# Kernel tuning notes

Measured on AMD Instinct MI355X. Metric: run time of the kernel, lower is better.

## Reference

```python
"""Two-layer hybrid decoder trunk (interleaved + parallel token mixers).

Layer 0 (even): macaron half-SwiGLU -> [multi-scale causal pooling mixer || chunked causal
spatial-gating mixer] as parallel head groups of one combined projection -> half-SwiGLU.
Layer 1 (odd):  macaron half-SwiGLU -> S5 complex-diagonal MIMO SSM (associative scan) + GLU
-> half-SwiGLU.
Every sub-layer: RMSNorm -> adaLN shift/scale from c -> f -> RMSNorm -> gated residual add.

Inputs:  x (BATCH, SEQ, D_MODEL) float32, c (BATCH, D_MODEL) float32, plus weights.
Output:  (BATCH, SEQ, D_MODEL).
"""
import math
import jax, jax.numpy as jnp
from jax import lax

D_MODEL = 1024
BATCH = 8
SEQ = 2048
DEPTH = 2

F32 = jnp.float32
EPS = 1e-6
N_SUB = 3
D_FF = ((8 * D_MODEL // 3 + 127) // 128) * 128
FFN_RES_WEIGHT = 0.5
D_MIX = D_MODEL
POOL_WINDOWS = (2, 4, 8, 16)
N_POOL = len(POOL_WINDOWS)
POOL_WIDTH = D_MIX // 2
POOL_GD = POOL_WIDTH // N_POOL
SGU_WIDTH = D_MIX // 2
SGU_HEADS = 4
SGU_HD = SGU_WIDTH // SGU_HEADS
CHUNK = 128
SSM_WIDTH = D_MIX
SSM_GROUP = 16
SSM_GROUPS = SSM_WIDTH // SSM_GROUP
SSM_STATE = 64
DT_MIN = 1e-3
DT_MAX = 1e-1
N_EVEN = (DEPTH + 1) // 2
N_ODD = DEPTH // 2


def rmsnorm(x, g):
    xf = x.astype(F32)
    y = xf * lax.rsqrt(jnp.mean(xf * xf, axis=-1, keepdims=True) + EPS)
    return (y * g.astype(F32)).astype(x.dtype)


def sublayer(x, fn, mod_k, g_pre, g_post, res_weight):
    shift, scale, gate = mod_k[:, 0, None, :], mod_k[:, 1, None, :], mod_k[:, 2, None, :]
    h = rmsnorm(x, g_pre) * (1.0 + scale) + shift
    y = rmsnorm(fn(h), g_post)
    return x + res_weight * gate * y


def swiglu(h, w_in, w_out):
    a, b = jnp.split(h @ w_in, 2, axis=-1)
    return (jax.nn.silu(a) * b) @ w_out


def pool_mixer(a, w_group, ch_scale):
    s_len = a.shape[1]
    cs = jnp.cumsum(a.astype(F32), axis=1)
    pos = jnp.arange(1, s_len + 1, dtype=F32)[None, :, None]
    diffs = []
    for g, w in enumerate(POOL_WINDOWS):
        sl = slice(g * POOL_GD, (g + 1) * POOL_GD)
        c_g = cs[..., sl]
        lagged = jnp.pad(c_g, ((0, 0), (w, 0), (0, 0)))[:, :s_len]
        mean = (c_g - lagged) / jnp.minimum(pos, float(w))
        diffs.append(mean - a[..., sl].astype(F32))
    d = jnp.stack(diffs, axis=2).astype(a.dtype)
    y = jnp.einsum('bsgi,gio->bsgo', d, w_group)
    return y.reshape(a.shape) * ch_scale


def sgu_mixer(z, ln_g, ln_b, w_s, b_s):
    u, v = jnp.split(z, 2, axis=-1)
    bsz, s_len, _ = u.shape
    vf = v.astype(F32).reshape(bsz, s_len, SGU_HEADS, SGU_HD)
    mu = jnp.mean(vf, axis=-1, keepdims=True)
    var = jnp.mean(jnp.square(vf - mu), axis=-1, keepdims=True)
    vn = ((vf - mu) * lax.rsqrt(var + EPS)).reshape(bsz, s_len, SGU_WIDTH) * ln_g + ln_b
    vn = vn.astype(u.dtype).reshape(bsz, s_len // CHUNK, CHUNK, SGU_HEADS, SGU_HD)
    causal = jnp.tril(jnp.ones((CHUNK, CHUNK), dtype=bool))
    w = jnp.where(causal[None], w_s, 0.0)
    s = jnp.einsum('hts,bcshd->bcthd', w, vn) + b_s.T[None, None, :, :, None]
    return u * s.reshape(bsz, s_len, SGU_WIDTH)


def s5_mixer(u, lam_re, lam_im, b_re, b_im, c_re, c_im, d_skip, log_dt, w_glu):
    bsz, s_len, _ = u.shape
    lam = lax.complex(lam_re.astype(F32), lam_im.astype(F32))
    dt = jnp.exp(log_dt.astype(F32))[:, None]
    lam_bar = jnp.exp(lam * dt)
    bmat = lax.complex(b_re.astype(F32), b_im.astype(F32))
    b_bar = ((lam_bar - 1.0) / lam)[..., None] * bmat
    cmat = lax.complex(c_re.astype(F32), c_im.astype(F32))
    uf = u.astype(F32)
    ug = uf.reshape(bsz, s_len, SSM_GROUPS, SSM_GROUP).astype(jnp.complex64)
    bu = jnp.einsum('gpn,bsgn->bsgp', b_bar, ug)
    a_seq = jnp.broadcast_to(lam_bar, (1, s_len) + lam_bar.shape)

    def combine(left, right):
        a_l, x_l = left
        a_r, x_r = right
        return a_r * a_l, a_r * x_l + x_r

    _, states = lax.associative_scan(combine, (a_seq, bu), axis=1)
    y = jnp.einsum('gnp,bsgp->bsgn', cmat, states).real.reshape(bsz, s_len, SSM_WIDTH)
    y = y + d_skip.astype(F32) * uf
    g = jax.nn.gelu(y).astype(u.dtype)
    a, b = jnp.split(g @ w_glu, 2, axis=-1)
    return a * jax.nn.sigmoid(b)


def setup_inputs(seed: int = 0) -> dict:
    key = jax.random.key(seed)
    ks = iter(jax.random.split(key, 32))

    def nrm(shape, scale):
        return jax.random.normal(next(ks), shape, F32) * scale

    D = D_MODEL
    x = nrm((BATCH, SEQ, D), 1.0)
    c = nrm((BATCH, D), 1.0)
    ada_w = nrm((DEPTH, D, N_SUB * 3 * D), 0.5 * D ** -0.5)
    ada_b = nrm((DEPTH, N_SUB * 3 * D), 0.02)
    norm_pre = 1.0 + nrm((DEPTH, N_SUB, D), 0.02)
    norm_post = 1.0 + nrm((DEPTH, N_SUB, D), 0.02)
    ffn_w_in = nrm((DEPTH, 2, D, 2 * D_FF), D ** -0.5)
    ffn_w_out = nrm((DEPTH, 2, D_FF, D), D_FF ** -0.5)
    ab_w_in = nrm((N_EVEN, D, POOL_WIDTH + 2 * SGU_WIDTH), D ** -0.5)
    pool_w = nrm((N_EVEN, N_POOL, POOL_GD, POOL_GD), POOL_GD ** -0.5)
    pool_scale = 1.0 + nrm((N_EVEN, POOL_WIDTH), 0.1)
    sgu_ln_g = 1.0 + nrm((N_EVEN, SGU_WIDTH), 0.02)
    sgu_ln_b = nrm((N_EVEN, SGU_WIDTH), 0.02)
    sgu_w = nrm((N_EVEN, SGU_HEADS, CHUNK, CHUNK), 0.5 * CHUNK ** -0.5)
    sgu_b = 1.0 + nrm((N_EVEN, SGU_HEADS, CHUNK), 0.02)
    ab_w_out = nrm((N_EVEN, POOL_WIDTH + SGU_WIDTH, D), (POOL_WIDTH + SGU_WIDTH) ** -0.5)
    ssm_w_in = nrm((N_ODD, D, SSM_WIDTH), D ** -0.5)
    n_idx = jnp.arange(SSM_STATE, dtype=F32)
    ssm_lam_re = -0.5 + nrm((N_ODD, SSM_GROUPS, SSM_STATE), 0.01)
    ssm_lam_im = jnp.pi * n_idx + nrm((N_ODD, SSM_GROUPS, SSM_STATE), 0.01)
    ssm_b_re = nrm((N_ODD, SSM_GROUPS, SSM_STATE, SSM_GROUP), (2 * SSM_GROUP) ** -0.5)
    ssm_b_im = nrm((N_ODD, SSM_GROUPS, SSM_STATE, SSM_GROUP), (2 * SSM_GROUP) ** -0.5)
    ssm_c_re = nrm((N_ODD, SSM_GROUPS, SSM_GROUP, SSM_STATE), SSM_STATE ** -0.5)
    ssm_c_im = nrm((N_ODD, SSM_GROUPS, SSM_GROUP, SSM_STATE), SSM_STATE ** -0.5)
    ssm_d = nrm((N_ODD, SSM_WIDTH), 1.0)
    ssm_log_dt = jax.random.uniform(next(ks), (N_ODD, SSM_GROUPS), F32,
                                    math.log(DT_MIN), math.log(DT_MAX))
    ssm_w_glu = nrm((N_ODD, SSM_WIDTH, 2 * D), SSM_WIDTH ** -0.5)
    return {'x': x, 'c': c, 'ada_w': ada_w, 'ada_b': ada_b,
            'norm_pre': norm_pre, 'norm_post': norm_post,
            'ffn_w_in': ffn_w_in, 'ffn_w_out': ffn_w_out,
            'ab_w_in': ab_w_in, 'pool_w': pool_w, 'pool_scale': pool_scale,
            'sgu_ln_g': sgu_ln_g, 'sgu_ln_b': sgu_ln_b, 'sgu_w': sgu_w, 'sgu_b': sgu_b,
            'ab_w_out': ab_w_out, 'ssm_w_in': ssm_w_in,
            'ssm_lam_re': ssm_lam_re, 'ssm_lam_im': ssm_lam_im,
            'ssm_b_re': ssm_b_re, 'ssm_b_im': ssm_b_im,
            'ssm_c_re': ssm_c_re, 'ssm_c_im': ssm_c_im,
            'ssm_d': ssm_d, 'ssm_log_dt': ssm_log_dt, 'ssm_w_glu': ssm_w_glu}


def reference(x, c, ada_w, ada_b, norm_pre, norm_post, ffn_w_in, ffn_w_out,
              ab_w_in, pool_w, pool_scale, sgu_ln_g, sgu_ln_b, sgu_w, sgu_b, ab_w_out,
              ssm_w_in, ssm_lam_re, ssm_lam_im, ssm_b_re, ssm_b_im, ssm_c_re, ssm_c_im,
              ssm_d, ssm_log_dt, ssm_w_glu):
    cond = jax.nn.silu(c)
    for l in range(DEPTH):
        mod = (cond @ ada_w[l] + ada_b[l]).reshape(-1, N_SUB, 3, D_MODEL)
        i = l // 2

        x = sublayer(x, lambda h: swiglu(h, ffn_w_in[l, 0], ffn_w_out[l, 0]),
                     mod[:, 0], norm_pre[l, 0], norm_post[l, 0], FFN_RES_WEIGHT)

        if l % 2 == 0:
            def mix(h):
                z = h @ ab_w_in[i]
                y_a = pool_mixer(z[..., :POOL_WIDTH], pool_w[i], pool_scale[i])
                y_b = sgu_mixer(jax.nn.gelu(z[..., POOL_WIDTH:]), sgu_ln_g[i], sgu_ln_b[i],
                                sgu_w[i], sgu_b[i])
                return jnp.concatenate([y_a, y_b], axis=-1) @ ab_w_out[i]
        else:
            def mix(h):
                return s5_mixer(h @ ssm_w_in[i], ssm_lam_re[i], ssm_lam_im[i],
                                ssm_b_re[i], ssm_b_im[i], ssm_c_re[i], ssm_c_im[i],
                                ssm_d[i], ssm_log_dt[i], ssm_w_glu[i])
        x = sublayer(x, mix, mod[:, 1], norm_pre[l, 1], norm_post[l, 1], 1.0)

        x = sublayer(x, lambda h: swiglu(h, ffn_w_in[l, 1], ffn_w_out[l, 1]),
                     mod[:, 2], norm_pre[l, 2], norm_post[l, 2], FFN_RES_WEIGHT)
    return x
```

## Files before the change

kernel.hip:

```cpp
#include <hip/hip_runtime.h>
#include <hip/hip_cooperative_groups.h>
#include <cstdio>
#include <cstdint>
namespace cg = cooperative_groups;
namespace pg8 {
#define PG8_LAS __attribute__((address_space(3)))
typedef unsigned short bf16_t;
typedef short bf16x8 __attribute__((ext_vector_type(8)));
typedef float f32x4 __attribute__((ext_vector_type(4)));
typedef unsigned u32x4 __attribute__((ext_vector_type(4)));
constexpr int BM = 256, BK = 64, HALF = 128, HTB = HALF * BK * 2  , STAGE_BYTES = 8 * HTB, NXCD = 8, WGM = 8;

__host__ __device__ __forceinline__ int lds_byte(int r, int c) { const int st = (r >> 4) * 2 + (c >> 5), rr = r & 15, cc = c & 31, ob = rr * 64 + cc * 2; return st * 1024 + (ob ^ (((ob >> 9) & 1) << 5)); }
__host__ __device__ __forceinline__ void stage_rc(int b, int& R, int& C) { const int st = b / 1024, sb = b % 1024, swz = sb ^ (((sb >> 9) & 1) << 5); R = (st >> 1) * 16 + swz / 64; C = (st & 1) * 32 + (swz % 64) / 2; }
__host__ __device__ __forceinline__ int perm32(int rho) { const int n = rho >> 4, i = rho & 15; return 8 * (i >> 2) + 4 * n + (i & 3); }

struct Unit { int pm, pn; };
struct Gemm { const bf16_t* A; const bf16_t* Bt; int M, N, K; };

struct StaticOrder {
    int nM, nN, nwg, G, c;
    __host__ __device__ void init(int M, int N, int G_, int c_) { nM = M / BM; nN = N / BM; nwg = nM * nN; G = G_; c = c_; }
    __host__ __device__ bool next(int i, Unit& u) const {
        const long L = (long)i * G + c; if (L >= nwg) return false;
// ... 133 lines not shown
#define XB_XCNT(j)  (256  + 64 * (j))
#define XB_XSUB(j)  (1280 + 64 * (j))
#define XB_XGEN(j)  (2304 + 64 * (j))
#define XB_TOP      3328
#define XB_TOPGEN   3392
#define XCD_BAR_WORDS 3456
#define XB_SPIN_CAP (1u << 18)

__device__ __forceinline__ unsigned xb_ld(unsigned* p)              { return __hip_atomic_load(p, __ATOMIC_RELAXED, __HIP_MEMORY_SCOPE_AGENT); }
__device__ __forceinline__ unsigned xb_add(unsigned* p, unsigned v) { return __hip_atomic_fetch_add(p, v, __ATOMIC_RELAXED, __HIP_MEMORY_SCOPE_AGENT); }
__device__ __forceinline__ unsigned xb_xcc_id() { return (unsigned)__builtin_amdgcn_s_getreg((3 << 11) | 20) & 0xFu; }
#define XB_SPIN(cond, bar) do { unsigned _sp = 0; while (cond) { __builtin_amdgcn_s_sleep(1); \
    if ((++_sp & 255u) == 0u) { if (xb_ld(&(bar)[XB_TMO])) break; if (_sp > XB_SPIN_CAP) { atomicAdd(&(bar)[XB_TMO], 1u); break; } } } } while (0)

struct XcdBarrier {
    unsigned* bar; unsigned x;
    volatile LAS unsigned* st;
};

__device__ __forceinline__ XcdBarrier xcd_barrier_post(unsigned* bar, volatile LAS unsigned* st) {
    XcdBarrier b; b.bar = bar; b.x = xb_xcc_id(); b.st = st;
    if (threadIdx.x == 0) (void)xb_add(&bar[XB_XCNT(b.x)], 1u);
    return b;
}
__device__ __forceinline__ void xcd_barrier_complete(unsigned* bar, unsigned x, unsigned& nloc, unsigned& nx) {
    const unsigned G = gridDim.x * gridDim.y * gridDim.z;
    unsigned sum, cnt, mine, sp = 0u;
    for (;;) {
        sum = 0u; cnt = 0u; mine = 0u;
#pragma unroll
        for (unsigned j = 0; j < 16; ++j) { const unsigned c = xb_ld(&bar[XB_XCNT(j)]); sum += c; cnt += (c > 0u) ? 1u : 0u; mine = (j == x) ? c : mine; }
        if (sum == G) break;
        __builtin_amdgcn_s_sleep(1);
        if ((++sp & 255u) == 0u) { if (xb_ld(&bar[XB_TMO])) break; if (sp > XB_SPIN_CAP) { atomicAdd(&bar[XB_TMO], 1u); break; } }
    }
    nloc = mine > 0u ? mine : 1u; nx = cnt > 0u ? cnt : 1u;
}

__device__ __forceinline__ void xcd_barrier(const XcdBarrier& b) {
    asm volatile("s_waitcnt vmcnt(0)" ::: "memory");
    __syncthreads();
    if (threadIdx.x == 0) {
        unsigned* bar = b.bar;
        __builtin_amdgcn_s_waitcnt(0);
        unsigned nloc = b.st[0], nx = b.st[1];
        if (nloc == 0u) { xcd_barrier_complete(bar, b.x, nloc, nx); b.st[0] = nloc; b.st[1] = nx; }
        const unsigned old = xb_add(&bar[XB_XSUB(b.x)], 1u);
        const unsigned gen = old / nloc;
        if (old + 1u == (gen + 1u) * nloc) {
            __builtin_amdgcn_fence(__ATOMIC_RELEASE, "agent");
            asm volatile("s_waitcnt vmcnt(0)" ::: "memory");
            const unsigned og = xb_add(&bar[XB_TOP], 1u);
            const unsigned tg = og / nx;
            if (og + 1u == (tg + 1u) * nx) xb_add(&bar[XB_TOPGEN], 1u);
            else XB_SPIN(xb_ld(&bar[XB_TOPGEN]) == tg, bar);
            __builtin_amdgcn_fence(__ATOMIC_ACQUIRE, "agent");
            xb_add(&bar[XB_XGEN(b.x)], 1u);
            asm volatile("s_waitcnt vmcnt(0)" ::: "memory");
        } else {
            XB_SPIN(xb_ld(&bar[XB_XGEN(b.x)]) == gen, bar);
            __builtin_amdgcn_fence(__ATOMIC_ACQUIRE, "agent");
            asm volatile("s_waitcnt vmcnt(0)" ::: "memory");
        }
    }
    __syncthreads();
}


#ifndef MK_PER_PHASE
#define MK_PER_PHASE 0
#endif
#define PROBE_MASK 0u
#define PROBE_N 0
#define PROBE_SYNC 0

constexpr int T_ = 16384, D_ = 1024, DFF = 2816, SEQ = 2048;
constexpr float EPS = 1e-6f;
constexpr size_t MiB = 1u << 20;
constexpr size_t WS_MOD = 0, WS_BAR = 768 * 1024, WS_LAML = 1 * MiB, WS_MW = 2 * MiB, WS_V = 14 * MiB, WS_WIN = 18 * MiB, WS_WOUT = 62 * MiB, WS_ABIN = 84 * MiB,
                 WS_ABOUT = 87 * MiB, WS_SSMIN = 89 * MiB, WS_GLU = 91 * MiB, WS_SMALL = 95 * MiB, WS_H = 96 * MiB, WS_F = 128 * MiB, WS_ACT = 160 * MiB,
                 WS_XB = 248 * MiB, WS_END = 280 * MiB;
constexpr size_t WS_Z = WS_ACT, WS_YCAT = WS_ACT + 48 * MiB;
constexpr size_t WS_U = WS_ACT, WS_YI = WS_ACT + 32 * MiB, WS_XS = WS_ACT + 64 * MiB, WS_G = WS_H, WS_SST = WS_F;
constexpr int LDS_BYTES = 135168;
constexpr int NPH = 24;

struct Args { const float* in[26]; float* out; unsigned char* ws; int ph_lo, ph_hi; };

__device__ __forceinline__ float dpp_f(float v, const int ctrl) { return v; }
#define DPP_ADD(v, ctrl) ((v) + __builtin_bit_cast(float, __builtin_amdgcn_update_dpp(0, __builtin_bit_cast(int, (v)), (ctrl), 0xf, 0xf, true)))
__device__ __forceinline__ float wave_sum(float v) {
    v = DPP_ADD(v, 0xB1);
    v = DPP_ADD(v, 0x4E);
    v = DPP_ADD(v, 0x141);
    v = DPP_ADD(v, 0x140);
    const int iv = __builtin_bit_cast(int, v);
    return (__builtin_bit_cast(float, __builtin_amdgcn_readlane(iv, 0)) + __builtin_bit_cast(float, __builtin_amdgcn_readlane(iv, 16))) +
           (__builtin_bit_cast(float, __builtin_amdgcn_readlane(iv, 32)) + __builtin_bit_cast(float, __builtin_amdgcn_readlane(iv, 48)));
}
__device__ __forceinline__ float bf2f(unsigned b) { return __uint_as_float(b << 16); }
__device__ __forceinline__ unsigned f2bf(float f) { unsigned u = __float_as_uint(f); return (u + 0x7fffu + ((u >> 16) & 1u)) >> 16; }
__device__ __forceinline__ f32x4 ld4bf(const bf16_t* p) { const u32x2 v = *(const u32x2*)p; f32x4 r; r.x = __uint_as_float(v.x << 16); r.y = __uint_as_float(v.x & 0xffff0000u); r.z = __uint_as_float(v.y << 16); r.w = __uint_as_float(v.y & 0xffff0000u); return r; }
__device__ __forceinline__ void st4bf(bf16_t* p, f32x4 v) { u32x2 w; w.x = cvt_pk_bf16(v.x, v.y); w.y = cvt_pk_bf16(v.z, v.w); *(u32x2*)p = w; }
__device__ __forceinline__ float gelu_tanh(float x) { const float t = 1.5957691216f * (x + 0.044715f * x * x * x); return x * __builtin_amdgcn_rcpf(1.0f + __expf(-t)); }

template <int MODE> struct EpiGated {
    static constexpr bool PERM = true, AFTER_DRAIN = false;
    bf16_t* O; int ldc;
    __device__ __forceinline__ void operator()(const f32x4 (&acc)[2][2][4][2], const pg8::Unit& u, int wr, int wc, int fr, int fq) const {
        const int row0 = u.pm * 256 + wr * 64 + fr, col0 = u.pn * 128 + wc * 32 + 8 * fq;
#pragma unroll
        for (int ai = 0; ai < 2; ++ai)
#pragma unroll
            for (int m = 0; m < 4; ++m) {
                bf16_t* rowp = O + (size_t)(row0 + ai * 128 + m * 16) * ldc + col0;
                float v[8];
#pragma unroll
                for (int n = 0; n < 2; ++n)
#pragma unroll
                    for (int i = 0; i < 4; ++i) { const float a = acc[ai][0][m][n][i], b = acc[ai][1][m][n][i];
                        v[n * 4 + i] = (MODE == 0) ? a * b * __builtin_amdgcn_rcpf(1.0f + __expf(-a)) : a * __builtin_amdgcn_rcpf(1.0f + __expf(-b)); }
                u32x4 w; w.x = cvt_pk_bf16(v[0], v[1]); w.y = cvt_pk_bf16(v[2], v[3]); w.z = cvt_pk_bf16(v[4], v[5]); w.w = cvt_pk_bf16(v[6], v[7]);
                *(u32x4*)rowp = w;
            }
    }
};
struct EpiPlain {
    static constexpr bool PERM = true, AFTER_DRAIN = false;
    bf16_t* O; int ldc; int gelu_from;
    __device__ __forceinline__ void operator()(const f32x4 (&acc)[2][2][4][2], const pg8::Unit& u, int wr, int wc, int fr, int fq) const {
        const int row0 = u.pm * 256 + wr * 64 + fr, col0 = u.pn * 256 + wc * 32 + 8 * fq; const bool gl = u.pn >= gelu_from;
#pragma unroll
        for (int ai = 0; ai < 2; ++ai)
#pragma unroll
            for (int m = 0; m < 4; ++m) {
                bf16_t* rowp = O + (size_t)(row0 + ai * 128 + m * 16) * ldc + col0;
#pragma unroll
                for (int bj = 0; bj < 2; ++bj) { f32x4 v0 = acc[ai][bj][m][0], v1 = acc[ai][bj][m][1];
                    if (gl) {
#pragma unroll
                        for (int i = 0; i < 4; ++i) { v0[i] = gelu_tanh(v0[i]); v1[i] = gelu_tanh(v1[i]); } }
                    u32x4 w; w.x = cvt_pk_bf16(v0[0], v0[1]); w.y = cvt_pk_bf16(v0[2], v0[3]); w.z = cvt_pk_bf16(v1[0], v1[1]); w.w = cvt_pk_bf16(v1[2], v1[3]);
                    *(u32x4*)(rowp + bj * 128) = w; }
            }
    }
};

struct TItem { const float* src; bf16_t* dst; int N, K; };
__device__ __forceinline__ TItem t_decode(const Args& a, unsigned char* ws, int r) {
    constexpr int I_IN = 16 * 176, I_OUT = 44 * 32, I_ABIN = 16 * 48, I_SQ = 16 * 32;
    const float* W; bf16_t* WT; int K, N, mode = 0;
    if (r < 4 * I_IN) { const int w = r / I_IN; r -= w * I_IN; W = a.in[6] + (size_t)w * 1024 * 5632; K = 1024; N = 5632; WT = (bf16_t*)(ws + WS_WIN) + (size_t)w * 5632 * 1024; mode = 1; }
    else if ((r -= 4 * I_IN) < 4 * I_OUT) { const int w = r / I_OUT; r -= w * I_OUT; W = a.in[7] + (size_t)w * 2816 * 1024; K = 2816; N = 1024; WT = (bf16_t*)(ws + WS_WOUT) + (size_t)w * 1024 * 2816; }
    else if ((r -= 4 * I_OUT) < I_ABIN) { W = a.in[8]; K = 1024; N = 1536; WT = (bf16_t*)(ws + WS_ABIN); }
    else if ((r -= I_ABIN) < I_SQ) { W = a.in[15]; K = 1024; N = 1024; WT = (bf16_t*)(ws + WS_ABOUT); }
    else if ((r -= I_SQ) < I_SQ) { W = a.in[16]; K = 1024; N = 1024; WT = (bf16_t*)(ws + WS_SSMIN); }
    else { r -= I_SQ; W = a.in[25]; K = 1024; N = 2048; WT = (bf16_t*)(ws + WS_GLU); mode = 1; }
    const int nblk = N / 32, kb = r / nblk, nb = r % nblk, k0 = 64 * kb, n0 = 32 * nb;
    int r0 = n0;
    if (mode) { const int half = N >> 1, hf = (n0 >= half) ? 1 : 0, j = n0 - hf * half; r0 = (j >> 7) * 256 + hf * 128 + (j & 127); }
    TItem t; t.src = W + (size_t)k0 * N + n0; t.dst = WT + (size_t)r0 * K + k0; t.N = N; t.K = K; return t;
}
__device__ __forceinline__ int t_remap(const int set, const int d) {
    if (set == 0) return d < 2816 ? d : 11264 + (d - 2816);
    if (set == 1) return d < 2816 ? 2816 + d : (d < 4224 ? 11264 + 1408 + (d - 2816) : 16896 + (d - 4224));
    if (set == 2) return d < 2816 ? 5632 + d : (d < 4224 ? 11264 + 2816 + (d - 2816) : 18176 + (d - 4224));
    return d < 2816 ? 8448 + d : 11264 + 4224 + (d - 2816);
// ... 195 lines not shown
            for (int m = 0; m < 2; ++m) Af[m] = *(const LAS bf16x8*)(As + (32 * wr + 16 * m + fr) * 272 + kk * 64 + fq * 16);
#pragma unroll
            for (int n = 0; n < 4; ++n) { const bf16x8 Bf = *(const LAS bf16x8*)(Bs + (64 * wc + 16 * n + fr) * 272 + kk * 64 + fq * 16);
#pragma unroll
                for (int m = 0; m < 2; ++m) acc[m][n] = __builtin_amdgcn_mfma_f32_16x16x32_bf16(Bf, Af[m], acc[m][n], 0, 0, 0); } }
#pragma unroll
        for (int m = 0; m < 2; ++m) { const int row = 32 * wr + 16 * m + fr;
#pragma unroll
            for (int n = 0; n < 4; ++n) { const int col = 64 * wc + 16 * n + 4 * fq;
                if (unit < 4) { const f32x4 sc = *(const f32x4*)(pool_scale + unit * 128 + col); st4bf(ycat + (size_t)(row0 + row) * 1024 + unit * 128 + col, acc[m][n] * sc); }
                else { const int hh = unit - 4; const f32x4 uu = ld4bf(z + (size_t)(row0 + row) * 1536 + 512 + hh * 128 + col); const float bs = sgu_b[hh * 128 + row];
                    st4bf(ycat + (size_t)(row0 + row) * 1024 + 512 + hh * 128 + col, uu * (acc[m][n] + bs)); } } }
    }
}

__device__ __forceinline__ void s1_phase(const int tidv, const bf16_t* u, const bf16_t* Wm, float* Sst, LAS unsigned char* L) {
    const int tid = tidv, lane = tid & 63, wave = __builtin_amdgcn_readfirstlane(tid >> 6), fr = lane & 15, fq = lane >> 4;
    for (int it = blockIdx.x; it < 256; it += gridDim.x) {
        const int g = it >> 2, cb = it & 3, colw = cb * 256 + wave * 32;
        bf16x8 Bf[2][8];
#pragma unroll
        for (int nt = 0; nt < 2; ++nt)
#pragma unroll
            for (int kk = 0; kk < 8; ++kk) { const int col = colw + nt * 16 + fr; Bf[nt][kk] = *(const bf16x8*)(u + ((size_t)col * 16 + 2 * kk + (fq >> 1)) * 1024 + g * 16 + (fq & 1) * 8); }
        __syncthreads();
#pragma unroll
        for (int e = 0; e < 8; ++e) { const int idx = tid + e * 512, r = idx >> 5, c = idx & 31; *(LAS u32x4*)(L + r * 528 + c * 16) = *(const u32x4*)(Wm + ((size_t)g * 128 + r) * 256 + c * 8); }
        __syncthreads();
        f32x4 acc[8][2];
#pragma unroll
        for (int mt = 0; mt < 8; ++mt) { acc[mt][0] = (f32x4){0.f, 0.f, 0.f, 0.f}; acc[mt][1] = (f32x4){0.f, 0.f, 0.f, 0.f}; }
#pragma unroll
        for (int mt = 0; mt < 8; ++mt)
#pragma unroll
            for (int kk = 0; kk < 8; ++kk) { const bf16x8 Af = *(const LAS bf16x8*)(L + (mt * 16 + fr) * 528 + kk * 64 + fq * 16);
                acc[mt][0] = __builtin_amdgcn_mfma_f32_16x16x32_bf16(Af, Bf[0][kk], acc[mt][0], 0, 0, 0);
                acc[mt][1] = __builtin_amdgcn_mfma_f32_16x16x32_bf16(Af, Bf[1][kk], acc[mt][1], 0, 0, 0); }
#pragma unroll
        for (int mt = 0; mt < 8; ++mt)
#pragma unroll
            for (int nt = 0; nt < 2; ++nt) { const int col = colw + nt * 16 + fr; *(f32x4*)(Sst + ((size_t)col * 64 + g) * 128 + mt * 16 + fq * 4) = acc[mt][nt]; }
    }
}
__device__ __forceinline__ void s2_phase(const int tidv, const float* Sst, const float* lamL, bf16_t* Xs) {
    if (tidv < 128) for (int gt = blockIdx.x * 128 + tidv; gt < 32768; gt += gridDim.x * 128) {
        const int b = gt >> 12, gp = gt & 4095; const float lr = lamL[gp * 2], li = lamL[gp * 2 + 1]; float xr = 0.f, xi = 0.f;
        for (int cb = 0; cb < 4; ++cb) { f32x2 sv[32];
#pragma unroll
            for (int c = 0; c < 32; ++c) sv[c] = *(const f32x2*)(Sst + ((size_t)(b * 128 + cb * 32 + c) * 4096 + gp) * 2);
#pragma unroll
            for (int c = 0; c < 32; ++c) { const size_t idx = ((size_t)(b * 128 + cb * 32 + c) * 4096 + gp) * 2; *(unsigned*)(Xs + idx) = cvt_pk_bf16(xr, xi);
                const float nr = lr * xr - li * xi + sv[c].x, ni = lr * xi + li * xr + sv[c].y; xr = nr; xi = ni; } }
    }
}
template <int HF> __device__ __forceinline__ void s3_half(const int tid, const int fr, const int fq, const int g, const int colw, const bf16_t* MV, const bf16x8 (&Bu)[2][8], const bf16x8 (&Bx)[2][4], bf16_t* gout, LAS unsigned char* L) {
    __syncthreads();
#pragma unroll
    for (int eb = 0; eb < 3; ++eb) {
#pragma unroll
        for (int e = 0; e < 4; ++e) { const int idx = tid + (eb * 4 + e) * 512, r = idx / 48, c = idx % 48; *(LAS u32x4*)(L + r * 784 + c * 16) = *(const u32x4*)(MV + ((size_t)g * 256 + HF * 128 + r) * 384 + c * 8); }
        asm volatile("" ::: "memory"); }
    __syncthreads();
#pragma unroll
    for (int mg = 0; mg < 2; ++mg) {
        f32x4 acc[4][2];
#pragma unroll
        for (int mt = 0; mt < 4; ++mt) { acc[mt][0] = (f32x4){0.f, 0.f, 0.f, 0.f}; acc[mt][1] = (f32x4){0.f, 0.f, 0.f, 0.f}; }
#pragma unroll
        for (int mt = 0; mt < 4; ++mt) {
#pragma unroll
            for (int kk = 0; kk < 12; ++kk) { if (kk < 8 && kk > ((HF * 8 + mg * 4 + mt) >> 1)) continue;
                const bf16x8 Af = *(const LAS bf16x8*)(L + ((mg * 4 + mt) * 16 + fr) * 784 + kk * 64 + fq * 16);
                if (kk < 8) { acc[mt][0] = __builtin_amdgcn_mfma_f32_16x16x32_bf16(Af, Bu[0][kk < 8 ? kk : 0], acc[mt][0], 0, 0, 0); acc[mt][1] = __builtin_amdgcn_mfma_f32_16x16x32_bf16(Af, Bu[1][kk < 8 ? kk : 0], acc[mt][1], 0, 0, 0); }
                else { acc[mt][0] = __builtin_amdgcn_mfma_f32_16x16x32_bf16(Af, Bx[0][kk >= 8 ? kk - 8 : 0], acc[mt][0], 0, 0, 0); acc[mt][1] = __builtin_amdgcn_mfma_f32_16x16x32_bf16(Af, Bx[1][kk >= 8 ? kk - 8 : 0], acc[mt][1], 0, 0, 0); } } }
#pragma unroll
        for (int mt = 0; mt < 4; ++mt)
#pragma unroll
            for (int nt = 0; nt < 2; ++nt) { const int col = colw + nt * 16 + fr, t = HF * 8 + mg * 4 + mt; const size_t o = ((size_t)col * 16 + t) * 1024 + g * 16 + fq * 4; f32x4 r;
#pragma unroll
                for (int i = 0; i < 4; ++i) r[i] = gelu_tanh(acc[mt][nt][i]);
                st4bf(gout + o, r); }
    }
}
__device__ __forceinline__ void s3_phase(const int tidv, const bf16_t* Xs, const bf16_t* MV, const bf16_t* u, bf16_t* gout, LAS unsigned char* L) {
    const int tid = tidv, lane = tid & 63, wave = __builtin_amdgcn_readfirstlane(tid >> 6), fr = lane & 15, fq = lane >> 4;
    for (int it = blockIdx.x; it < 256; it += gridDim.x) {
        const int g = it >> 2, cb = it & 3, colw = cb * 256 + wave * 32;
        bf16x8 Bu[2][8], Bx[2][4];
#pragma unroll
        for (int nt = 0; nt < 2; ++nt) { const int col = colw + nt * 16 + fr;
#pragma unroll
            for (int kk = 0; kk < 8; ++kk) Bu[nt][kk] = *(const bf16x8*)(u + ((size_t)col * 16 + 2 * kk + (fq >> 1)) * 1024 + g * 16 + (fq & 1) * 8);
#pragma unroll
            for (int kk = 0; kk < 4; ++kk) Bx[nt][kk] = *(const bf16x8*)(Xs + ((size_t)col * 64 + g) * 128 + kk * 32 + fq * 8); }
        s3_half<0>(tid, fr, fq, g, colw, MV, Bu, Bx, gout, L);
        s3_half<1>(tid, fr, fq, g, colw, MV, Bu, Bx, gout, L);
    }
}

__global__ void __launch_bounds__(512, 2) mega(Args a) {
    extern __shared__ __attribute__((aligned(16))) unsigned char lds_raw[];
    LAS unsigned char* L = (LAS unsigned char*)lds_raw;
    cg::grid_group grid = cg::this_grid();
    volatile LAS unsigned* stw = (volatile LAS unsigned*)(L + 131072);
    if (threadIdx.x < 2) stw[threadIdx.x] = 0u;
    __syncthreads();
    const XcdBarrier xbar = xcd_barrier_post((unsigned*)(a.ws + WS_BAR), stw);
    if (a.ph_lo > a.ph_hi) grid.sync();
    unsigned char* ws = a.ws;
    const float* x_in = a.in[0]; float* out = a.out;
    const float* norm_pre = a.in[4]; const float* norm_post = a.in[5];
    const float* mod = (const float*)(ws + WS_MOD);
    bf16_t* XB = (bf16_t*)(ws + WS_XB); bf16_t* H = (bf16_t*)(ws + WS_H); bf16_t* F = (bf16_t*)(ws + WS_F); bf16_t* ACT = (bf16_t*)(ws + WS_ACT);
    const int G = gridDim.x, bx = blockIdx.x;
#define MODP(l, s) (mod + (size_t)(l) * 8 * 9216 + (s) * 3072)
#define NPRE(l, s) (norm_pre + ((l) * 3 + (s)) * 1024)
#define NPOST(l, s) (norm_post + ((l) * 3 + (s)) * 1024)
    for (int ph = a.ph_lo; ph < a.ph_hi; ++ph) {
        int nrep = 1; if ((PROBE_MASK >> ph) & 1u) nrep += PROBE_N;
        for (int rep = 0; rep < nrep; ++rep) {
        int tidv = threadIdx.x; asm volatile("" : "+v"(tidv));
        switch (ph) {
        case 0: p0_phase(tidv, a, L, rep == 0); break;
        case 1: r_phase<false, true, false, false>(tidv, x_in, nullptr, nullptr, H, nullptr, nullptr, 0.f, NPRE(0, 0), MODP(0, 0)); break;
        case 4: r_phase<true, true, false, true>(tidv, x_in, F, XB, H, NPOST(0, 0), MODP(0, 0), 0.5f, NPRE(0, 1), MODP(0, 1)); break;
        case 8: case 11: case 14: case 20: {
            int lp, sp, ln, sn; float rw;
            if (ph == 8) { lp = 0; sp = 1; ln = 0; sn = 2; rw = 1.0f; } else if (ph == 11) { lp = 0; sp = 2; ln = 1; sn = 0; rw = 0.5f; }
            else if (ph == 14) { lp = 1; sp = 0; ln = 1; sn = 1; rw = 0.5f; } else { lp = 1; sp = 1; ln = 1; sn = 2; rw = 1.0f; }
            r_phase<true, true, true, true>(tidv, XB, F, XB, H, NPOST(lp, sp), MODP(lp, sp), rw, NPRE(ln, sn), MODP(ln, sn)); } break;
        case 23: r_phase<true, false, true, false>(tidv, XB, F, out, nullptr, NPOST(1, 2), MODP(1, 2), 0.5f, nullptr, nullptr); break;
        case 2: case 9: case 12: case 21: {
            const int w = (ph == 2) ? 0 : (ph == 9) ? 1 : (ph == 12) ? 2 : 3;
            pg8::Gemm g{H, (const bf16_t*)(ws + WS_WIN) + (size_t)w * 5632 * 1024, T_, 2 * DFF, D_}; pg8::StaticOrder S; S.init(T_, 2 * DFF, G, bx);
            EpiGated<0> E{ACT, DFF}; pg8::gemm_phase<EpiGated<0>, pg8::StaticOrder, true, true>(L, g, S, E, tidv); } break;
        case 3: case 10: case 13: case 22: case 5: case 7: case 15: {
            pg8::Gemm g; EpiPlain E;
            if (ph == 5) { g = pg8::Gemm{H, (const bf16_t*)(ws + WS_ABIN), T_, 1536, D_}; E = EpiPlain{(bf16_t*)(ws + WS_Z), 1536, 2}; }
            else if (ph == 7) { g = pg8::Gemm{(const bf16_t*)(ws + WS_YCAT), (const bf16_t*)(ws + WS_ABOUT), T_, D_, D_}; E = EpiPlain{F, D_, 1 << 30}; }
            else if (ph == 15) { g = pg8::Gemm{H, (const bf16_t*)(ws + WS_SSMIN), T_, D_, D_}; E = EpiPlain{(bf16_t*)(ws + WS_U), D_, 1 << 30}; }
            else { const int w = (ph == 3) ? 0 : (ph == 10) ? 1 : (ph == 13) ? 2 : 3;
                g = pg8::Gemm{ACT, (const bf16_t*)(ws + WS_WOUT) + (size_t)w * 1024 * 2816, T_, D_, DFF}; E = EpiPlain{F, D_, 1 << 30}; }
            pg8::StaticOrder S; S.init(g.M, g.N, G, bx);
            pg8::gemm_phase<EpiPlain, pg8::StaticOrder, true, true>(L, g, S, E, tidv); } break;
        case 6: mix0_phase(tidv, (const bf16_t*)(ws + WS_Z), (const bf16_t*)(ws + WS_SMALL), a.in[10], a.in[11], a.in[12], (const bf16_t*)(ws + WS_SMALL) + 65536, a.in[14], (bf16_t*)(ws + WS_YCAT), L); break;
        case 16: s1_phase(tidv, (const bf16_t*)(ws + WS_U), (const bf16_t*)(ws + WS_V), (float*)(ws + WS_SST), L); break;
        case 17: s2_phase(tidv, (const float*)(ws + WS_SST), (const float*)(ws + WS_LAML), (bf16_t*)(ws + WS_XS)); break;
        case 18: s3_phase(tidv, (const bf16_t*)(ws + WS_XS), (const bf16_t*)(ws + WS_MW), (const bf16_t*)(ws + WS_U), (bf16_t*)(ws + WS_G), L); break;
        case 19: { pg8::Gemm g{(const bf16_t*)(ws + WS_G), (const bf16_t*)(ws + WS_GLU), T_, 2 * D_, D_}; pg8::StaticOrder S; S.init(T_, 2 * D_, G, bx);
            EpiGated<1> E{F, D_}; pg8::gemm_phase<EpiGated<1>, pg8::StaticOrder, true, true>(L, g, S, E, tidv); } break;
        default: break;
        }
        }
        if (ph == 2 || ph == 9 || ph == 12) {
            int first = 1408 - 5 * G; if (first < 0 || first >= G) first = 0;
            if (bx >= first) { int t2 = threadIdx.x; asm volatile("" : "+v"(t2)); const int wv = __builtin_amdgcn_readfirstlane(t2 >> 6);
                t_run(a, ws, L, wv, t2 & 63, ph == 2 ? 1 : (ph == 9 ? 2 : 3), (bx - first) * 8 + wv, (G - first) * 8); } }
        if (ph + 1 < a.ph_hi) { xcd_barrier(xbar); for (int s = 0; s < PROBE_SYNC; ++s) xcd_barrier(xbar); }
    }
}

extern "C" void kernel_launch(void* const* d_in, const int* in_sizes, int n_in, void* d_out, int out_size, void* d_ws, size_t ws_size, hipStream_t stream) {
    static int grid = 0;
    if (grid == 0) {
        if (n_in != 26 || in_sizes[0] != T_ * D_ || out_size != T_ * D_ || ws_size < WS_END) { fprintf(stderr, "kernel_launch: unexpected shapes (n_in %d, in0 %d, out %d, ws %zu)\n", n_in, n_in > 0 ? in_sizes[0] : -1, out_size, ws_size); grid = -1; return; }
        int dev = 0, cus = 0, per_cu = 0;
        if (hipGetDevice(&dev) != hipSuccess || hipDeviceGetAttribute(&cus, hipDeviceAttributeMultiprocessorCount, dev) != hipSuccess) { grid = -1; return; }
        if (hipFuncSetAttribute((const void*)mega, hipFuncAttributeMaxDynamicSharedMemorySize, LDS_BYTES) != hipSuccess) { fprintf(stderr, "kernel_launch: hipFuncSetAttribute failed\n"); grid = -1; return; }
        if (hipOccupancyMaxActiveBlocksPerMultiprocessor(&per_cu, (const void*)mega, 512, LDS_BYTES) != hipSuccess || per_cu < 1) { fprintf(stderr, "kernel_launch: occupancy query gave %d\n", per_cu); per_cu = 1; (void)hipGetLastError(); }
        grid = cus * per_cu;
    }
    if (grid < 0) return;
    (void)hipMemsetAsync((char*)d_ws, 0, 1 * MiB, stream);
    Args a{};
    for (int i = 0; i < 26; ++i) a.in[i] = (const float*)d_in[i];
    a.out = (float*)d_out; a.ws = (unsigned char*)d_ws;
#if MK_PER_PHASE
    for (int ph = 0; ph < NPH; ++ph) { a.ph_lo = ph; a.ph_hi = ph + 1; hipLaunchKernelGGL(mega, dim3(grid), dim3(512), LDS_BYTES, stream, a); }
#else
    a.ph_lo = 0; a.ph_hi = NPH;
    void* args[] = {&a};
    hipError_t e = hipLaunchCooperativeKernel((const void*)mega, dim3(grid), dim3(512), args, LDS_BYTES, stream);
    if (e != hipSuccess) fprintf(stderr, "kernel_launch: cooperative launch failed: %s (grid %d)\n", hipGetErrorString(e), grid);
#endif
}
```

Before: 1.556 ms.

## Fuse S5 SSM chunk-state, inter-chunk scan and output phases into one phase

Replaces the three SSM phases (chunk-state GEMM, associative scan across chunks, output GEMM with GELU) with a single per-group phase. Each block computes the chunk states with MFMA into LDS, runs the complex diagonal recurrence across chunks in LDS, and feeds the resulting bf16 states straight into the output MFMA. This removes two grid-wide barriers and the global round trips of the state and scanned-state tensors. In exchange LDS use per block grows, and the serial 128-step scan runs on only 128 threads per block.

After: 1.516 ms. 1.03x faster.

```diff
diff --git a/kernel.hip b/kernel.hip
--- a/kernel.hip
+++ b/kernel.hip
@@ -239,7 +239,7 @@
                  WS_XB = 248 * MiB, WS_END = 280 * MiB;
 constexpr size_t WS_Z = WS_ACT, WS_YCAT = WS_ACT + 48 * MiB;
 constexpr size_t WS_U = WS_ACT, WS_YI = WS_ACT + 32 * MiB, WS_XS = WS_ACT + 64 * MiB, WS_G = WS_H, WS_SST = WS_F;
-constexpr int LDS_BYTES = 135168;
+constexpr int LDS_BYTES = 139264;
 constexpr int NPH = 24;
 
 struct Args { const float* in[26]; float* out; unsigned char* ws; int ph_lo, ph_hi; };
@@ -601,6 +601,35 @@
                 st4bf(gout + o, r); }
     }
 }
+__device__ __forceinline__ void s3_half_rt(const int HF, const int tid, const int fr, const int fq, const int g, const int colw, const bf16_t* MV, const bf16x8 (&Bu)[2][8], const bf16x8 (&Bx)[2][4], bf16_t* gout, LAS unsigned char* L) {
+    __syncthreads();
+#pragma unroll
+    for (int eb = 0; eb < 3; ++eb) {
+#pragma unroll
+        for (int e = 0; e < 4; ++e) { const int idx = tid + (eb * 4 + e) * 512, r = idx / 48, c = idx % 48; *(LAS u32x4*)(L + r * 784 + c * 16) = *(const u32x4*)(MV + ((size_t)g * 256 + HF * 128 + r) * 384 + c * 8); }
+        asm volatile("" ::: "memory"); }
+    __syncthreads();
+#pragma unroll
+    for (int mg = 0; mg < 2; ++mg) {
+        f32x4 acc[4][2];
+#pragma unroll
+        for (int mt = 0; mt < 4; ++mt) { acc[mt][0] = (f32x4){0.f, 0.f, 0.f, 0.f}; acc[mt][1] = (f32x4){0.f, 0.f, 0.f, 0.f}; }
+#pragma unroll
+        for (int mt = 0; mt < 4; ++mt) {
+#pragma unroll
+            for (int kk = 0; kk < 12; ++kk) { if (kk < 8 && kk > ((HF * 8 + mg * 4 + mt) >> 1)) continue;
+                const bf16x8 Af = *(const LAS bf16x8*)(L + ((mg * 4 + mt) * 16 + fr) * 784 + kk * 64 + fq * 16);
+                if (kk < 8) { acc[mt][0] = __builtin_amdgcn_mfma_f32_16x16x32_bf16(Af, Bu[0][kk < 8 ? kk : 0], acc[mt][0], 0, 0, 0); acc[mt][1] = __builtin_amdgcn_mfma_f32_16x16x32_bf16(Af, Bu[1][kk < 8 ? kk : 0], acc[mt][1], 0, 0, 0); }
+                else { acc[mt][0] = __builtin_amdgcn_mfma_f32_16x16x32_bf16(Af, Bx[0][kk >= 8 ? kk - 8 : 0], acc[mt][0], 0, 0, 0); acc[mt][1] = __builtin_amdgcn_mfma_f32_16x16x32_bf16(Af, Bx[1][kk >= 8 ? kk - 8 : 0], acc[mt][1], 0, 0, 0); } } }
+#pragma unroll
+        for (int mt = 0; mt < 4; ++mt)
+#pragma unroll
+            for (int nt = 0; nt < 2; ++nt) { const int col = colw + nt * 16 + fr, t = HF * 8 + mg * 4 + mt; const size_t o = ((size_t)col * 16 + t) * 1024 + g * 16 + fq * 4; f32x4 r;
+#pragma unroll
+                for (int i = 0; i < 4; ++i) r[i] = gelu_tanh(acc[mt][nt][i]);
+                st4bf(gout + o, r); }
+    }
+}
 __device__ __forceinline__ void s3_phase(const int tidv, const bf16_t* Xs, const bf16_t* MV, const bf16_t* u, bf16_t* gout, LAS unsigned char* L) {
     const int tid = tidv, lane = tid & 63, wave = __builtin_amdgcn_readfirstlane(tid >> 6), fr = lane & 15, fq = lane >> 4;
     for (int it = blockIdx.x; it < 256; it += gridDim.x) {
@@ -617,11 +646,60 @@
     }
 }
 
+__device__ __forceinline__ void ssm_phase(const int tidv, const bf16_t* u, const bf16_t* Wm, const bf16_t* MV, const float* lamL, bf16_t* gout, LAS unsigned char* L) {
+    const int tid = tidv, lane = tid & 63, wave = __builtin_amdgcn_readfirstlane(tid >> 6), fr = lane & 15, fq = lane >> 4;
+    for (int it = blockIdx.x; it < 256; it += gridDim.x) {
+        const int g = it >> 2, cb = it & 3, colw = cb * 256 + wave * 32;
+        bf16x8 Bu[2][8], Bx[2][4];
+#pragma unroll
+        for (int nt = 0; nt < 2; ++nt) { const int col = colw + nt * 16 + fr;
+#pragma unroll
+            for (int kk = 0; kk < 8; ++kk) Bu[nt][kk] = *(const bf16x8*)(u + ((size_t)col * 16 + 2 * kk + (fq >> 1)) * 1024 + g * 16 + (fq & 1) * 8); }
+        __syncthreads();
+#pragma unroll
+        for (int e = 0; e < 8; ++e) { const int idx = tid + e * 512, r = idx >> 5, c = idx & 31; *(LAS u32x4*)(L + r * 528 + c * 16) = *(const u32x4*)(Wm + ((size_t)g * 128 + r) * 256 + c * 8); }
+        __syncthreads();
+#pragma unroll
+        for (int nt = 0; nt < 2; ++nt) {
+            f32x4 acc[8];
+#pragma unroll
+            for (int mt = 0; mt < 8; ++mt) acc[mt] = (f32x4){0.f, 0.f, 0.f, 0.f};
+#pragma unroll
+            for (int mt = 0; mt < 8; ++mt)
+#pragma unroll
+                for (int kk = 0; kk < 8; ++kk) { const bf16x8 Af = *(const LAS bf16x8*)(L + (mt * 16 + fr) * 528 + kk * 64 + fq * 16);
+                    acc[mt] = __builtin_amdgcn_mfma_f32_16x16x32_bf16(Af, Bu[nt][kk], acc[mt], 0, 0, 0); }
+            if (nt == 1) __syncthreads();
+            const int slot = (1 - nt) * 128 + wave * 16 + fr;
+#pragma unroll
+            for (int mt = 0; mt < 8; ++mt) *(LAS f32x4*)(L + slot * 528 + (mt * 16 + fq * 4) * 4) = acc[mt];
+        }
+        __syncthreads();
+        if (tid < 128) {
+            const int bl = tid >> 6, p = tid & 63; const float lr = lamL[(g * 64 + p) * 2], li = lamL[(g * 64 + p) * 2 + 1]; float xr = 0.f, xi = 0.f;
+#pragma unroll 8
+            for (int c = 0; c < 128; ++c) { const int slot = (1 - ((c >> 4) & 1)) * 128 + (bl * 4 + (c >> 5)) * 16 + (c & 15);
+                LAS unsigned char* sp = L + slot * 528 + p * 8; const f32x2 s = *(const LAS f32x2*)sp; *(LAS unsigned*)sp = cvt_pk_bf16(xr, xi);
+                const float nr = lr * xr - li * xi + s.x, ni = lr * xi + li * xr + s.y; xr = nr; xi = ni; }
+        }
+        __syncthreads();
+#pragma unroll
+        for (int nt = 0; nt < 2; ++nt) { const int slot = (1 - nt) * 128 + wave * 16 + fr;
+#pragma unroll
+            for (int kk = 0; kk < 4; ++kk) { u32x4 w;
+                w.x = *(const LAS unsigned*)(L + slot * 528 + (kk * 16 + fq * 4 + 0) * 8); w.y = *(const LAS unsigned*)(L + slot * 528 + (kk * 16 + fq * 4 + 1) * 8);
+                w.z = *(const LAS unsigned*)(L + slot * 528 + (kk * 16 + fq * 4 + 2) * 8); w.w = *(const LAS unsigned*)(L + slot * 528 + (kk * 16 + fq * 4 + 3) * 8);
+                Bx[nt][kk] = __builtin_bit_cast(bf16x8, w); } }
+#pragma unroll 1
+        for (int hf = 0; hf < 2; ++hf) s3_half_rt(hf, tid, fr, fq, g, colw, MV, Bu, Bx, gout, L);
+    }
+}
+
 __global__ void __launch_bounds__(512, 2) mega(Args a) {
     extern __shared__ __attribute__((aligned(16))) unsigned char lds_raw[];
     LAS unsigned char* L = (LAS unsigned char*)lds_raw;
     cg::grid_group grid = cg::this_grid();
-    volatile LAS unsigned* stw = (volatile LAS unsigned*)(L + 131072);
+    volatile LAS unsigned* stw = (volatile LAS unsigned*)(L + LDS_BYTES - 64);
     if (threadIdx.x < 2) stw[threadIdx.x] = 0u;
     __syncthreads();
     const XcdBarrier xbar = xcd_barrier_post((unsigned*)(a.ws + WS_BAR), stw);
@@ -636,6 +714,7 @@
 #define NPRE(l, s) (norm_pre + ((l) * 3 + (s)) * 1024)
 #define NPOST(l, s) (norm_post + ((l) * 3 + (s)) * 1024)
     for (int ph = a.ph_lo; ph < a.ph_hi; ++ph) {
+        if (ph == 17 || ph == 18) continue;
         int nrep = 1; if ((PROBE_MASK >> ph) & 1u) nrep += PROBE_N;
         for (int rep = 0; rep < nrep; ++rep) {
         int tidv = threadIdx.x; asm volatile("" : "+v"(tidv));
@@ -663,9 +742,7 @@
             pg8::StaticOrder S; S.init(g.M, g.N, G, bx);
             pg8::gemm_phase<EpiPlain, pg8::StaticOrder, true, true>(L, g, S, E, tidv); } break;
         case 6: mix0_phase(tidv, (const bf16_t*)(ws + WS_Z), (const bf16_t*)(ws + WS_SMALL), a.in[10], a.in[11], a.in[12], (const bf16_t*)(ws + WS_SMALL) + 65536, a.in[14], (bf16_t*)(ws + WS_YCAT), L); break;
-        case 16: s1_phase(tidv, (const bf16_t*)(ws + WS_U), (const bf16_t*)(ws + WS_V), (float*)(ws + WS_SST), L); break;
-        case 17: s2_phase(tidv, (const float*)(ws + WS_SST), (const float*)(ws + WS_LAML), (bf16_t*)(ws + WS_XS)); break;
-        case 18: s3_phase(tidv, (const bf16_t*)(ws + WS_XS), (const bf16_t*)(ws + WS_MW), (const bf16_t*)(ws + WS_U), (bf16_t*)(ws + WS_G), L); break;
+        case 16: ssm_phase(tidv, (const bf16_t*)(ws + WS_U), (const bf16_t*)(ws + WS_V), (const bf16_t*)(ws + WS_MW), (const float*)(ws + WS_LAML), (bf16_t*)(ws + WS_G), L); break;
         case 19: { pg8::Gemm g{(const bf16_t*)(ws + WS_G), (const bf16_t*)(ws + WS_GLU), T_, 2 * D_, D_}; pg8::StaticOrder S; S.init(T_, 2 * D_, G, bx);
             EpiGated<1> E{F, D_}; pg8::gemm_phase<EpiGated<1>, pg8::StaticOrder, true, true>(L, g, S, E, tidv); } break;
         default: break;
```
